# Optimization experiments

Hardware: AMD Instinct MI355X
Metric: run time of the kernel (lower is better)

The kernel has to match this reference:

```python
"""Two-layer hybrid decoder trunk.

Each layer has three pre-RMSNorm residual sub-layers:
  1. parallel head-group token mixer (Hymba-style): one combined input projection whose
     columns are partitioned among three mixers, all reading the same normalised input:
       A) stick-breaking attention (8 heads x 64, strictly causal, no positional encoding)
       B) chunked spatial-gating MLP (gMLP SGU, 4 channel groups x 64, causal 128x128 per chunk)
       C) gated linear attention (GLA, 4 heads, dk=32, dv=64, low-rank data-dependent gate)
     the three group outputs are concatenated (512+256+256 = 1024) into one output projection.
  2. cross-attention (4 heads) into 256 fixed memory tokens.
  3. PEER product-key expert retrieval FFN (16384 single-neuron experts, 8 heads, top-16).
A final RMSNorm is applied to the residual stream.

Inputs : x (BATCH, SEQ, D_MODEL) float32, mem (BATCH, 256, D_MODEL) float32, per-layer
         parameters stacked on a leading DEPTH axis.
Output : (BATCH, SEQ, D_MODEL)
"""
import jax, jax.numpy as jnp
from jax import lax
import numpy as np

D_MODEL = 1024
BATCH = 16
SEQ = 2048
DEPTH = 2

N_MEM = 256
EPS = 1e-6

SB_HEADS = 8
SB_HEAD_DIM = 64
SB_WIDTH = SB_HEADS * SB_HEAD_DIM
SB_BLOCK = 128
SG_GROUPS = 4
SG_GROUP_DIM = 64
SG_WIDTH = SG_GROUPS * SG_GROUP_DIM
SG_CHUNK = 128
GLA_HEADS = 4
GLA_DK = 32
GLA_DV = 64
GLA_KEY_WIDTH = GLA_HEADS * GLA_DK
GLA_WIDTH = GLA_HEADS * GLA_DV
GLA_GATE_RANK = 16
GLA_TAU = 16.0
GLA_CHUNK = 128

MIX_WIDTH = SB_WIDTH + SG_WIDTH + GLA_WIDTH
IN_SPLITS = [SB_WIDTH, SB_WIDTH, SB_WIDTH,
             SG_WIDTH, SG_WIDTH,
             GLA_KEY_WIDTH, GLA_KEY_WIDTH,
             GLA_WIDTH, GLA_WIDTH,
             GLA_GATE_RANK]
IN_WIDTH = sum(IN_SPLITS)

X_HEADS = 4
X_HEAD_DIM = D_MODEL // X_HEADS

PEER_HEADS = 8
PEER_KEYS = 128
PEER_N = PEER_KEYS * PEER_KEYS
PEER_DQ = 128
PEER_TOPK = 16
PEER_TOKENS = 128


def rmsnorm(x, gain):
    xf = x.astype(jnp.float32)
    y = xf * lax.rsqrt(jnp.mean(xf * xf, axis=-1, keepdims=True) + EPS)
    return (y * gain.astype(jnp.float32)).astype(x.dtype)


def stick_breaking_attention(q, k, v):
    S = q.shape[2]
    scale = SB_HEAD_DIM ** -0.5
    outs = []
    for start in range(0, S, SB_BLOCK):
        end = start + SB_BLOCK
        kb, vb = k[:, :, :end], v[:, :, :end]
        z = jnp.einsum('bhtd,bhsd->bhts', q[:, :, start:end], kb).astype(jnp.float32) * scale
        t_pos = start + jnp.arange(SB_BLOCK)[:, None]
        s_pos = jnp.arange(end)[None, :]
        mask = s_pos < t_pos
        log_not = jnp.where(mask, jax.nn.log_sigmoid(-z), 0.0)
        later = lax.cumsum(log_not, axis=3, reverse=True) - log_not
        w = jnp.where(mask, jnp.exp(jax.nn.log_sigmoid(z) + later), 0.0)
        outs.append(jnp.einsum('bhts,bhsd->bhtd', w.astype(vb.dtype), vb))
    return jnp.concatenate(outs, axis=2)


def spatial_gating(u, v, v_gain, w_s, b_s):
    B, S, _ = u.shape
    u = jax.nn.gelu(u)
    v = rmsnorm(jax.nn.gelu(v), v_gain)
    v = v.reshape(B, S // SG_CHUNK, SG_CHUNK, SG_GROUPS, SG_GROUP_DIM)
    causal = jnp.tril(jnp.ones((SG_CHUNK, SG_CHUNK), dtype=bool))
    w = jnp.where(causal, w_s, jnp.zeros_like(w_s))
    mixed = jnp.einsum('gts,bcsgd->bctgd', w, v) + b_s.T[:, :, None]
    return u * mixed.reshape(B, S, SG_WIDTH)


def gated_linear_attention(q, k, v, log_a):
    B, H, S, dk = q.shape
    dv = v.shape[-1]
    n = S // GLA_CHUNK

    def chunks(t):
        t = t.astype(jnp.float32).reshape(B, H, n, GLA_CHUNK, t.shape[-1])
        return jnp.moveaxis(t, 2, 0)

    qc = chunks(q) * dk ** -0.5
    kc, vc, gc = chunks(k), chunks(v), chunks(log_a)
    causal = jnp.tril(jnp.ones((GLA_CHUNK, GLA_CHUNK), dtype=bool))[:, :, None]

    def step(state, inp):
        qi, ki, vi, gi = inp
        b = jnp.cumsum(gi, axis=2)
        o_inter = jnp.einsum('bhtk,bhkv->bhtv', qi * jnp.exp(b), state)
        diff = b[:, :, :, None, :] - b[:, :, None, :, :]
        decay = jnp.exp(jnp.where(causal, diff, -jnp.inf))
        scores = jnp.einsum('bhtk,bhsk,bhtsk->bhts', qi, ki, decay)
        o_intra = jnp.einsum('bhts,bhsv->bhtv', scores, vi)
        b_end = b[:, :, -1:, :]
        state = (jnp.exp(b_end[:, :, 0, :, None]) * state
                 + jnp.einsum('bhsk,bhsv->bhkv', ki * jnp.exp(b_end - b), vi))
        return state, o_inter + o_intra

    state0 = jnp.zeros((B, H, dk, dv), jnp.float32)
    _, o = lax.scan(step, state0, (qc, kc, vc, gc))
    o = jnp.moveaxis(o, 0, 2).reshape(B, H, S, dv)
    return o.astype(v.dtype)


def hybrid_mixer(h, w_in, sg_v_gain, sg_w_spatial, sg_b_spatial,
                 gla_w_gate, gla_b_gate, gla_out_gain, w_out):
    B, S, _ = h.shape
    proj = h @ w_in
    offsets = np.cumsum(IN_SPLITS)[:-1].tolist()
    sb_q, sb_k, sb_v, sg_u, sg_v, g_q, g_k, g_v, g_o, g_a = jnp.split(proj, offsets, axis=-1)

    def heads(t, n_heads):
        return t.reshape(B, S, n_heads, -1).transpose(0, 2, 1, 3)

    y_sb = stick_breaking_attention(heads(sb_q, SB_HEADS), heads(sb_k, SB_HEADS), heads(sb_v, SB_HEADS))
    y_sb = y_sb.transpose(0, 2, 1, 3).reshape(B, S, SB_WIDTH)

    y_sg = spatial_gating(sg_u, sg_v, sg_v_gain, sg_w_spatial, sg_b_spatial)

    log_a = jax.nn.log_sigmoid((g_a @ gla_w_gate + gla_b_gate).astype(jnp.float32)) / GLA_TAU
    y_gla = gated_linear_attention(heads(g_q, GLA_HEADS), heads(g_k, GLA_HEADS),
                                   heads(g_v, GLA_HEADS), heads(log_a, GLA_HEADS))
    y_gla = y_gla.transpose(0, 2, 1, 3)
    y_gla = rmsnorm(y_gla, gla_out_gain.reshape(GLA_HEADS, GLA_DV)).reshape(B, S, GLA_WIDTH)
    y_gla = y_gla * jax.nn.silu(g_o)

    return jnp.concatenate([y_sb, y_sg, y_gla], axis=-1) @ w_out


def memory_cross_attention(h, mem, mem_gain, w_q, w_kv, w_o):
    B, S, D = h.shape
    m = rmsnorm(mem, mem_gain)
    q = (h @ w_q).reshape(B, S, X_HEADS, X_HEAD_DIM)
    k, v = jnp.split(m @ w_kv, 2, axis=-1)
    k = k.reshape(B, -1, X_HEADS, X_HEAD_DIM)
    v = v.reshape(B, -1, X_HEADS, X_HEAD_DIM)
    s = jnp.einsum('bthd,bmhd->bhtm', q, k).astype(jnp.float32) * X_HEAD_DIM ** -0.5
    p = jax.nn.softmax(s, axis=-1).astype(v.dtype)
    o = jnp.einsum('bhtm,bmhd->bthd', p, v).reshape(B, S, D)
    return o @ w_o


def peer_ffn(h, w_q, sub_keys, expert_u, expert_v):
    B, S, D = h.shape
    tokens = h.reshape(-1, PEER_TOKENS, D)

    def block(xt):
        T = xt.shape[0]
        q = (xt @ w_q).reshape(T, PEER_HEADS, 2, PEER_DQ // 2)
        scores = jnp.einsum('thpd,hpnd->thpn', q, sub_keys).astype(jnp.float32)
        s_top, i_top = lax.top_k(scores, PEER_TOPK)
        cand = s_top[:, :, 0, :, None] + s_top[:, :, 1, None, :]
        cand_idx = i_top[:, :, 0, :, None] * PEER_KEYS + i_top[:, :, 1, None, :]
        c_s, c_i = lax.top_k(cand.reshape(T, PEER_HEADS, -1), PEER_TOPK)
        idx = jnp.take_along_axis(cand_idx.reshape(T, PEER_HEADS, -1), c_i, axis=-1)
        g = jax.nn.softmax(c_s, axis=-1).astype(xt.dtype)
        act = jax.nn.gelu(jnp.einsum('td,thkd->thk', xt, expert_u[idx]))
        return jnp.einsum('thk,thkd->td', g * act, expert_v[idx])

    return lax.map(block, tokens).reshape(B, S, D)


def setup_inputs(seed: int = 0) -> dict:
    key = jax.random.key(seed)
    ks = jax.random.split(key, 22)
    L, D = DEPTH, D_MODEL

    def nrm(k, shape, scale):
        return jax.random.normal(k, shape, jnp.float32) * scale

    def gain(k, shape):
        return 1.0 + 0.05 * jax.random.normal(k, shape, jnp.float32)

    return {
        'x': nrm(ks[0], (BATCH, SEQ, D), 1.0),
        'mem': nrm(ks[1], (BATCH, N_MEM, D), 1.0),
        'norm_mix': gain(ks[2], (L, D)),
        'w_in': nrm(ks[3], (L, D, IN_WIDTH), D ** -0.5),
        'sg_v_gain': gain(ks[4], (L, SG_WIDTH)),
        'sg_w_spatial': nrm(ks[5], (L, SG_GROUPS, SG_CHUNK, SG_CHUNK), SG_CHUNK ** -0.5),
        'sg_b_spatial': gain(ks[6], (L, SG_GROUPS, SG_CHUNK)),
        'gla_w_gate': nrm(ks[7], (L, GLA_GATE_RANK, GLA_KEY_WIDTH), GLA_GATE_RANK ** -0.5),
        'gla_b_gate': gain(ks[8], (L, GLA_KEY_WIDTH)),
        'gla_out_gain': gain(ks[9], (L, GLA_WIDTH)),
        'w_out': nrm(ks[10], (L, MIX_WIDTH, D), MIX_WIDTH ** -0.5),
        'norm_mem': gain(ks[11], (L, D)),
        'mem_gain': gain(ks[12], (L, D)),
        'w_cq': nrm(ks[13], (L, D, D), D ** -0.5),
        'w_ckv': nrm(ks[14], (L, D, 2 * D), D ** -0.5),
        'w_co': nrm(ks[15], (L, D, D), D ** -0.5),
        'norm_ffn': gain(ks[16], (L, D)),
        'peer_w_q': nrm(ks[17], (L, D, PEER_HEADS * PEER_DQ), D ** -0.5),
        'peer_sub_keys': nrm(ks[18], (L, PEER_HEADS, 2, PEER_KEYS, PEER_DQ // 2), (PEER_DQ // 2) ** -0.5),
        'peer_u': nrm(ks[19], (L, PEER_N, D), D ** -0.5),
        'peer_v': nrm(ks[20], (L, PEER_N, D), (PEER_HEADS * PEER_TOPK) ** -0.5),
        'final_gain': gain(ks[21], (D,)),
    }


def reference(x, mem, norm_mix, w_in, sg_v_gain, sg_w_spatial, sg_b_spatial,
              gla_w_gate, gla_b_gate, gla_out_gain, w_out, norm_mem, mem_gain,
              w_cq, w_ckv, w_co, norm_ffn, peer_w_q, peer_sub_keys, peer_u, peer_v,
              final_gain):
    for l in range(DEPTH):
        h = rmsnorm(x, norm_mix[l])
        x = x + hybrid_mixer(h, w_in[l], sg_v_gain[l], sg_w_spatial[l], sg_b_spatial[l],
                             gla_w_gate[l], gla_b_gate[l], gla_out_gain[l], w_out[l])
        h = rmsnorm(x, norm_mem[l])
        x = x + memory_cross_attention(h, mem, mem_gain[l], w_cq[l], w_ckv[l], w_co[l])
        h = rmsnorm(x, norm_ffn[l])
        x = x + peer_ffn(h, peer_w_q[l], peer_sub_keys[l], peer_u[l], peer_v[l])
    return rmsnorm(x, final_gain)
```

## Files before the change

kernel.hip:

```cpp
#include <hip/hip_runtime.h>
#include <hip/hip_cooperative_groups.h>
#include <cstdio>
#include <cstdint>
#include <cmath>
namespace cg = cooperative_groups;

#ifndef PHMASK
#define PHMASK 0xFFFF
#endif
#define EN(n) (((PHMASK) >> (n)) & 1)
#ifndef PROBE_REP_K
#define PROBE_REP_K (-2)
#endif
#ifndef MK_ONE_LAUNCH
#define MK_ONE_LAUNCH 1
#endif

#define LAS __attribute__((address_space(3)))
typedef unsigned short bf16_t;
typedef short bf16x8 __attribute__((ext_vector_type(8)));
typedef short s16x4 __attribute__((ext_vector_type(4)));
typedef short v4i16_t __attribute__((ext_vector_type(4)));
typedef float f32x4 __attribute__((ext_vector_type(4)));
typedef float f32x2 __attribute__((ext_vector_type(2)));
// ... 799 lines not shown
#pragma unroll
    for (int i = 0; i < N; ++i) *(LAS u32x4*)(d + (I0 + i) * 16 * XA_PITCH) = v[i];
}
DI void xattn_unit(const Frame& F, const bf16_t* CQ, const bf16_t* Kl, const bf16_t* VTl, bf16_t* O, int pm, int h) {
    LAS char* img = (LAS char*)F.lds;
    const int lane = F.lane, r32 = lane & 31, hh = lane >> 5, b = pm >> 3;
    const size_t tok = (size_t)pm * 256 + F.wave * 32 + r32;
    { u32x4 sk[16]; xattn_load<1024, 0, 16>(Kl + (size_t)b * 256 * 1024 + h * 256, F.tid, sk); xattn_store<0, 16>(img, F.tid, sk); }
    const bf16_t* qrow = CQ + tok * 1024 + h * 256 + 8 * hh;
    bf16x8 qn = *(const bf16x8*)qrow;
    LDS_SYNC();
    u32x4 sv0[8]; xattn_load<256, 0, 8>(VTl + (size_t)(b * 4 + h) * 256 * 256, F.tid, sv0);
    f32x16 acc[8];
#pragma unroll
    for (int kb = 0; kb < 8; ++kb)
#pragma unroll
        for (int r = 0; r < 16; ++r) acc[kb][r] = 0.f;
#pragma unroll 1
    for (int ks = 0; ks < 16; ++ks) {
        const bf16x8 q = qn;
        qn = *(const bf16x8*)(qrow + 16 * (ks < 15 ? ks + 1 : ks));
        const LAS char* kp = img + r32 * XA_PITCH + (16 * ks + 8 * hh) * 2;
#pragma unroll
        for (int kb = 0; kb < 8; ++kb) acc[kb] = MFMA32(*(LAS const bf16x8*)(kp + kb * 32 * XA_PITCH), q, acc[kb]);
    }
    float mx = -INFINITY;
#pragma unroll
    for (int kb = 0; kb < 8; ++kb)
#pragma unroll
        for (int r = 0; r < 16; ++r) mx = fmaxf(mx, acc[kb][r]);
    mx = fmaxf(mx, __shfl_xor(mx, 32));
    float sum = 0.f;
#pragma unroll
    for (int kb = 0; kb < 8; ++kb)
#pragma unroll
        for (int r = 0; r < 16; ++r) { const float p = fexp2(acc[kb][r] - mx); acc[kb][r] = p; sum += p; }
    sum += __shfl_xor(sum, 32);
    const float inv = 1.0f / sum;
    bf16x8 pf[8][2];
#pragma unroll
    for (int kb = 0; kb < 8; ++kb) {
        pf[kb][0] = pack8(acc[kb][0], acc[kb][1], acc[kb][2], acc[kb][3], acc[kb][4], acc[kb][5], acc[kb][6], acc[kb][7]);
        pf[kb][1] = pack8(acc[kb][8], acc[kb][9], acc[kb][10], acc[kb][11], acc[kb][12], acc[kb][13], acc[kb][14], acc[kb][15]);
    }
    LDS_SYNC();
    { u32x4 sv1[8]; xattn_load<256, 8, 8>(VTl + (size_t)(b * 4 + h) * 256 * 256, F.tid, sv1); xattn_store<0, 8>(img, F.tid, sv0); xattn_store<8, 8>(img, F.tid, sv1); }
    LDS_SYNC();
    bf16_t* orow = O + tok * 1024 + h * 256 + 4 * hh;
#pragma unroll 1
    for (int db = 0; db < 8; ++db) {
        f32x16 o;
#pragma unroll
        for (int r = 0; r < 16; ++r) o[r] = 0.f;
#pragma unroll
        for (int kb = 0; kb < 8; ++kb)
#pragma unroll
            for (int s2 = 0; s2 < 2; ++s2) {
                const LAS char* vp = img + (db * 32 + r32) * XA_PITCH + (32 * kb + 16 * s2 + 4 * hh) * 2;
                const bf16x8 vf = cat8(*(LAS const s16x4*)vp, *(LAS const s16x4*)(vp + 16));
                o = MFMA32(vf, pf[kb][s2], o);
            }
#pragma unroll
        for (int g = 0; g < 4; ++g) { u32x2 w; w.x = cvtpk(o[4 * g] * inv, o[4 * g + 1] * inv); w.y = cvtpk(o[4 * g + 2] * inv, o[4 * g + 3] * inv); *(u32x2*)(orow + 32 * db + 8 * g) = w; }
    }
    LDS_SYNC();
}

DI unsigned key_pack(float v, unsigned tag, unsigned mask) { const unsigned b = __float_as_uint(v); const unsigned mono = b ^ ((unsigned)((int)b >> 31) | 0x80000000u); return (mono & ~mask) | tag; }
DI float key_val(unsigned k, unsigned mask) { const unsigned mono = k & ~mask; const unsigned b = (mono & 0x80000000u) ? (mono ^ 0x80000000u) : ~mono; return __uint_as_float(b); }
#define CE(a, b) do { const unsigned _h = (a) > (b) ? (a) : (b); const unsigned _l = (a) > (b) ? (b) : (a); (a) = _h; (b) = _l; } while (0)
#define SORT16_DESC(v) do { CE(v[0], v[1]); CE(v[2], v[3]); CE(v[0], v[2]); CE(v[1], v[3]); CE(v[1], v[2]); CE(v[4], v[5]); CE(v[6], v[7]); CE(v[4], v[6]); CE(v[5], v[7]); CE(v[5], v[6]); CE(v[0], v[4]); CE(v[2], v[6]); CE(v[2], v[4]); CE(v[1], v[5]); CE(v[3], v[7]); CE(v[3], v[5]); CE(v[1], v[2]); CE(v[3], v[4]); CE(v[5], v[6]); CE(v[8], v[9]); CE(v[10], v[11]); CE(v[8], v[10]); CE(v[9], v[11]); CE(v[9], v[10]); CE(v[12], v[13]); CE(v[14], v[15]); CE(v[12], v[14]); CE(v[13], v[15]); CE(v[13], v[14]); CE(v[8], v[12]); CE(v[10], v[14]); CE(v[10], v[12]); CE(v[9], v[13]); CE(v[11], v[15]); CE(v[11], v[13]); CE(v[9], v[10]); CE(v[11], v[12]); CE(v[13], v[14]); CE(v[0], v[8]); CE(v[4], v[12]); CE(v[4], v[8]); CE(v[2], v[10]); CE(v[6], v[14]); CE(v[6], v[10]); CE(v[2], v[4]); CE(v[6], v[8]); CE(v[10], v[12]); CE(v[1], v[9]); CE(v[5], v[13]); CE(v[5], v[9]); CE(v[3], v[11]); CE(v[7], v[15]); CE(v[7], v[11]); CE(v[3], v[5]); CE(v[7], v[9]); CE(v[11], v[13]); CE(v[1], v[2]); CE(v[3], v[4]); CE(v[5], v[6]); CE(v[7], v[8]); CE(v[9], v[10]); CE(v[11], v[12]); CE(v[13], v[14]); } while (0)
#define BITONIC16_DESC(v) do { CE(v[0], v[8]); CE(v[1], v[9]); CE(v[2], v[10]); CE(v[3], v[11]); CE(v[4], v[12]); CE(v[5], v[13]); CE(v[6], v[14]); CE(v[7], v[15]); CE(v[0], v[4]); CE(v[1], v[5]); CE(v[2], v[6]); CE(v[3], v[7]); CE(v[8], v[12]); CE(v[9], v[13]); CE(v[10], v[14]); CE(v[11], v[15]); CE(v[0], v[2]); CE(v[1], v[3]); CE(v[4], v[6]); CE(v[5], v[7]); CE(v[8], v[10]); CE(v[9], v[11]); CE(v[12], v[14]); CE(v[13], v[15]); CE(v[0], v[1]); CE(v[2], v[3]); CE(v[4], v[5]); CE(v[6], v[7]); CE(v[8], v[9]); CE(v[10], v[11]); CE(v[12], v[13]); CE(v[14], v[15]); } while (0)
#define MERGE_TOP16(T, v) do { _Pragma("unroll") for (int _i = 0; _i < 16; ++_i) T[_i] = T[_i] > v[15 - _i] ? T[_i] : v[15 - _i]; BITONIC16_T(T); } while (0)
DI void bitonic16(unsigned (&v)[16]) { BITONIC16_DESC(v); }
#define BITONIC16_T(T) bitonic16(T)
DI void route_level1(const bf16_t* PQ, const bf16_t* SK  , int tile, int h, int lane, unsigned (&tpk)[2][16]) {
    const int r32 = lane & 31, hh = lane >> 5; const size_t m = (size_t)tile * 32 + r32;
    bf16x8 qfa[2][4];
#pragma unroll
    for (int p = 0; p < 2; ++p)
#pragma unroll
        for (int ks = 0; ks < 4; ++ks) qfa[p][ks] = *(const bf16x8*)(PQ + m * 1024 + h * 128 + p * 64 + 16 * ks + 8 * hh);
    bf16x8 an[4];
#define RT_LOADA(p_, nb_) do { const bf16_t* skp_ = SK + ((size_t)(h * 2 + (p_)) * 128) * 64; _Pragma("unroll") for (int ks_ = 0; ks_ < 4; ++ks_) an[ks_] = *(const bf16x8*)(skp_ + (size_t)((nb_) * 32 + r32) * 64 + 16 * ks_ + 8 * hh); } while (0)
    RT_LOADA(0, 0);
#pragma unroll
    for (int p = 0; p < 2; ++p) {
        unsigned T[16];
#pragma unroll
        for (int i = 0; i < 16; ++i) T[i] = 0u;
#pragma unroll 1
        for (int nb = 0; nb < 4; ++nb) {
            bf16x8 a[4];
#pragma unroll
            for (int ks = 0; ks < 4; ++ks) a[ks] = an[ks];
            if (nb < 3) RT_LOADA(p, nb + 1); else if (p == 0) RT_LOADA(1, 0);
            f32x16 acc;
#pragma unroll
            for (int r = 0; r < 16; ++r) acc[r] = 0.f;
#pragma unroll
            for (int ks = 0; ks < 4; ++ks) acc = MFMA32(a[ks], qfa[p][ks], acc);
            unsigned v[16];
#pragma unroll
            for (int r = 0; r < 16; ++r) v[r] = key_pack(acc[r], (unsigned)(nb * 32 + crow(r, hh)), 127u);
            SORT16_DESC(v);
            MERGE_TOP16(T, v);
        }
        unsigned pv[16];
#pragma unroll
        for (int i = 0; i < 16; ++i) pv[i] = (unsigned)__shfl_xor((int)T[i], 32);
        MERGE_TOP16(T, pv);
#pragma unroll
        for (int i = 0; i < 16; ++i) tpk[p][i] = T[i];
    }
#undef RT_LOADA
}
DI void route_level2(const unsigned (&tpk)[2][16], size_t m, int h, int lane, int* IDX, float* Gw, unsigned* SCL, const LAS unsigned* SCT  , LAS char* scr  ) {
    { u32x4 w0, w1, w2, w3;
#pragma unroll
      for (int q = 0; q < 4; ++q) {
          w0[q] = (tpk[0][4 * q] & 127u) | ((tpk[0][4 * q + 1] & 127u) << 8) | ((tpk[0][4 * q + 2] & 127u) << 16) | ((tpk[0][4 * q + 3] & 127u) << 24);
          w1[q] = (tpk[1][4 * q] & 127u) | ((tpk[1][4 * q + 1] & 127u) << 8) | ((tpk[1][4 * q + 2] & 127u) << 16) | ((tpk[1][4 * q + 3] & 127u) << 24); }
      (void)w2; (void)w3;
      *(LAS u32x4*)(scr + lane * 48) = w0; *(LAS u32x4*)(scr + lane * 48 + 16) = w1; }
    float av[16], bv[16];
#pragma unroll
    for (int i = 0; i < 16; ++i) { av[i] = key_val(tpk[0][i], 127u); bv[i] = key_val(tpk[1][i], 127u); }
    unsigned cv[16];
#pragma unroll
    for (int i = 0; i < 16; ++i) cv[i] = 0u;
#pragma unroll
    for (int i = 0; i < 16; ++i)
#pragma unroll
        for (int jj = 0; jj < 16; ++jj) if ((i + 1) * (jj + 1) <= 16) {
            unsigned x = key_pack(av[i] + bv[jj], (unsigned)(i * 16 + jj), 255u);
#pragma unroll
            for (int pos = (i + 1) * (jj + 1) - 1; pos < 16; ++pos) CE(cv[pos], x);
        }
    const float cmax = key_val(cv[0], 255u);
    float e[16]; float sum = 0.f;
#pragma unroll
    for (int k = 0; k < 16; ++k) { e[k] = fexp2((key_val(cv[k], 255u) - cmax) * LOG2E); sum += e[k]; }
    const float inv = 1.0f / sum;
    int id[16];
#pragma unroll
    for (int k = 0; k < 16; ++k) {
        const unsigned ij = cv[k] & 255u;
        const unsigned n0 = *(LAS const unsigned char*)(scr + lane * 48 + (ij >> 4)), n1 = *(LAS const unsigned char*)(scr + lane * 48 + 16 + (ij & 15u));
        id[k] = (int)(n0 * 128u + n1);
    }
    { int* ip = IDX + m * 128 + h * 16;
#pragma unroll
      for (int k = 0; k < 16; k += 4) *(int4*)(ip + k) = make_int4(id[k], id[k + 1], id[k + 2], id[k + 3]);
      unsigned* sp = SCL + m * 128 + h * 16;
#pragma unroll
      for (int k = 0; k < 16; k += 4) { u32x4 w;
#pragma unroll
          for (int q = 0; q < 4; ++q) w[q] = SCT[id[k + q]];
          *(u32x4*)(sp + k) = w; }
      float* gp = Gw + m * 128 + h * 16;
#pragma unroll
      for (int k = 0; k < 16; k += 4) *(f32x4*)(gp + k) = (f32x4){e[k] * inv, e[k + 1] * inv, e[k + 2] * inv, e[k + 3] * inv}; }
}
DI void route_pair(const bf16_t* PQ, const bf16_t* SK, int* IDX, float* Gw, unsigned* SCL, const LAS unsigned* SCT, int tileA, int h, int lane, LAS char* scr) {
    unsigned tA[2][16], tB[2][16];
    route_level1(PQ, SK, tileA, h, lane, tA);
    route_level1(PQ, SK, tileA + 1, h, lane, tB);
    const bool hi = lane >= 32;
#pragma unroll
    for (int p = 0; p < 2; ++p)
#pragma unroll
        for (int i = 0; i < 16; ++i) tA[p][i] = hi ? tB[p][i] : tA[p][i];
    route_level2(tA, (size_t)(tileA + (hi ? 1 : 0)) * 32 + (lane & 31), h, lane, IDX, Gw, SCL, SCT, scr);
}

#define FP4PAIR(w, bsel) __builtin_amdgcn_cvt_scalef32_pk_f32_fp4((w), 1.0f, (bsel))
typedef __bf16 bf16p_t __attribute__((ext_vector_type(2)));
#define FP4BF(w, bsel) __builtin_amdgcn_cvt_scalef32_pk_bf16_fp4((w), 1.0f, (bsel))
#define DOT2(accf, xw, ub) accf = __builtin_amdgcn_fdot2_f32_bf16(__builtin_bit_cast(bf16p_t, (xw)), (ub), accf, false)
typedef int v8i_t __attribute__((ext_vector_type(8)));
typedef short s16x2_t __attribute__((ext_vector_type(2)));
DI f32x4 mfma_x4u4(const u32x4 a, const u32x4 b, const f32x4 c) {
    const v8i_t aa = {(int)a.x, (int)a.y, (int)a.z, (int)a.w, 0, 0, 0, 0}, bb = {(int)b.x, (int)b.y, (int)b.z, (int)b.w, 0, 0, 0, 0};
    return __builtin_amdgcn_mfma_scale_f32_16x16x128_f8f6f4(aa, bb, c, 4, 4, 0, 0x7F7F7F7F, 0, 0x7F7F7F7F);
}
DI void peer_wave(const Frame& F, const Args& args, bool last, const unsigned char* Ub, const unsigned char* Vb, const unsigned* SCL, const int* IDX, const float* Gw, bf16_t* XB, float* SS) {
    const int lane = F.lane, j16 = lane & 15, kb = lane >> 4;
    LAS unsigned char* xs = F.lds + F.wave * 1536;
    LAS unsigned char* zr = F.lds + NWAVES * 1536;
    { unsigned zz; asm volatile("v_mov_b32 %0, 0" : "=v"(zz)); *(LAS u32x4*)(zr + 16 * lane) = (u32x4){zz, zz, zz, zz}; }
    const LAS unsigned char* xrd = j16 < 3 ? xs + 512 * j16 + 16 * kb : zr;
    constexpr int UPITCH = 528;
    LAS unsigned char* stg = F.lds + 78848 + F.wave * (16 * UPITCH);
    LAS unsigned char* stw = stg + (lane >> 5) * UPITCH + 16 * (lane & 31);
    const LAS unsigned char* strd = stg + j16 * UPITCH + 16 * kb;
    u32x2 A[16], B[16];
    u32x4 UA[8], UB[8];
#define PW_ISSUE(buf, tab, idv, sub) do { _Pragma("unroll") for (int i_ = 0; i_ < 16; ++i_) { const int e_ = __builtin_amdgcn_readlane(idv, (sub) * 16 + i_); buf[i_] = *(const u32x2*)((tab) + (size_t)e_ * 512 + 8 * lane); } } while (0)
#define PU_ISSUE(buf, idv, sub) do { _Pragma("unroll") for (int i_ = 0; i_ < 8; ++i_) { const int e_ = __shfl(idv, (sub) * 16 + 2 * i_ + (lane >> 5)); \
            buf[i_] = *(const u32x4*)(Ub + (size_t)e_ * 512 + 16 * (lane & 31)); } } while (0)
#define PU_DOTS(buf, sub, dreg) do { f32x4 c_ = {0.f, 0.f, 0.f, 0.f}; asm volatile("" ::: "memory"); \
        _Pragma("unroll") for (int i_ = 0; i_ < 8; ++i_) *(LAS u32x4*)(stw + i_ * (2 * UPITCH)) = buf[i_];        \
        _Pragma("unroll") for (int s_ = 0; s_ < 8; ++s_) { const u32x4 xq_ = *(const LAS u32x4*)(xrd + 64 * s_), bq_ = *(const LAS u32x4*)(strd + 64 * s_); c_ = mfma_x4u4(xq_, bq_, c_); } \
        const float dv_ = __shfl(fmaf(c_[2], xs3, fmaf(c_[1], xs2, c_[0] * xs1)), j16); if (kb == (sub)) dreg = dv_; } while (0)
#define PW_ACCUM(buf, cv, sub) do { _Pragma("unroll") for (int i_ = 0; i_ < 16; ++i_) { \
            const float cf_ = __builtin_bit_cast(float, __builtin_amdgcn_readlane(__builtin_bit_cast(int, cv), (sub) * 16 + i_)); const f32x2 cf2_ = {cf_, cf_}; \
            _Pragma("unroll") for (int q_ = 0; q_ < 2; ++q_) { acc[4 * q_] += cf2_ * FP4PAIR(buf[i_][q_], 0); acc[4 * q_ + 1] += cf2_ * FP4PAIR(buf[i_][q_], 1); acc[4 * q_ + 2] += cf2_ * FP4PAIR(buf[i_][q_], 2); acc[4 * q_ + 3] += cf2_ * FP4PAIR(buf[i_][q_], 3); } } } while (0)
    LAS float* cs = (LAS float*)(F.lds + 13312 + F.wave * 8192);
    {
    int m = F.gw;
    u32x4 xa = *(const u32x4*)(XB + (size_t)m * 1024 + 16 * lane), xb = *(const u32x4*)(XB + (size_t)m * 1024 + 16 * lane + 8);
    int id0 = IDX[(size_t)m * 128 + lane], id1 = IDX[(size_t)m * 128 + 64 + lane];
    float g0 = Gw[(size_t)m * 128 + lane], g1 = Gw[(size_t)m * 128 + 64 + lane];
    unsigned sc0 = SCL[(size_t)m * 128 + lane], sc1 = SCL[(size_t)m * 128 + 64 + lane];
    float ssl = lane < 16 ? SS[(size_t)m * 16 + lane] : 0.f;
    PU_ISSUE(UA, id0, 0);
    int it = 0;
#pragma unroll 1
    for (; m < MTOK; m += F.NGW, ++it) {
        unsigned xp[8];
#pragma unroll
        for (int i = 0; i < 4; ++i) { xp[i] = xa[i]; xp[4 + i] = xb[i]; }
        PU_ISSUE(UB, id0, 1);
        const int mn = m + F.NGW < MTOK ? m + F.NGW : m;
        const u32x4 nxa = *(const u32x4*)(XB + (size_t)mn * 1024 + 16 * lane), nxb = *(const u32x4*)(XB + (size_t)mn * 1024 + 16 * lane + 8);
        const int nid0 = IDX[(size_t)mn * 128 + lane], nid1 = IDX[(size_t)mn * 128 + 64 + lane];
        const float ng0 = Gw[(size_t)mn * 128 + lane], ng1 = Gw[(size_t)mn * 128 + 64 + lane];
        const unsigned nsc0 = SCL[(size_t)mn * 128 + lane], nsc1 = SCL[(size_t)mn * 128 + 64 + lane];
        const float nssl = lane < 16 ? SS[(size_t)mn * 16 + lane] : 0.f;
        float xs1, xs2, xs3;
        {
          float xr_[16]; float am = 0.f;
#pragma unroll
          for (int i = 0; i < 8; ++i) { xr_[2 * i] = bflo(xp[i]); xr_[2 * i + 1] = bfhi(xp[i]); am = fmaxf(am, fmaxf(fabsf(xr_[2 * i]), fabsf(xr_[2 * i + 1]))); }
          am = wave_max(am);
          int eb = (int)((__builtin_bit_cast(unsigned, am) >> 23) & 0xFFu); eb = eb < 40 ? 40 : eb;
          xs1 = __builtin_bit_cast(float, (unsigned)(eb - 1) << 23); xs2 = xs1 * 0.25f; xs3 = xs1 * 0.03125f;
#pragma unroll
          for (int t = 0; t < 3; ++t) {
              const float sc_ = t == 0 ? xs1 : t == 1 ? xs2 : xs3;
              u32x2 w;
#pragma unroll
              for (int hw = 0; hw < 2; ++hw) {
                  unsigned ww = 0;
                  ww = __builtin_amdgcn_cvt_scalef32_pk_fp4_f32(ww, xr_[8 * hw + 0], xr_[8 * hw + 1], sc_, 0); ww = __builtin_amdgcn_cvt_scalef32_pk_fp4_f32(ww, xr_[8 * hw + 2], xr_[8 * hw + 3], sc_, 1);
                  ww = __builtin_amdgcn_cvt_scalef32_pk_fp4_f32(ww, xr_[8 * hw + 4], xr_[8 * hw + 5], sc_, 2); ww = __builtin_amdgcn_cvt_scalef32_pk_fp4_f32(ww, xr_[8 * hw + 6], xr_[8 * hw + 7], sc_, 3);
                  w[hw] = ww;
                  if (t < 2) {
                      const f32x2 q0 = __builtin_amdgcn_cvt_scalef32_pk_f32_fp4(ww, sc_, 0), q1 = __builtin_amdgcn_cvt_scalef32_pk_f32_fp4(ww, sc_, 1), q2 = __builtin_amdgcn_cvt_scalef32_pk_f32_fp4(ww, sc_, 2), q3 = __builtin_amdgcn_cvt_scalef32_pk_f32_fp4(ww, sc_, 3);
                      xr_[8 * hw + 0] -= q0.x; xr_[8 * hw + 1] -= q0.y; xr_[8 * hw + 2] -= q1.x; xr_[8 * hw + 3] -= q1.y; xr_[8 * hw + 4] -= q2.x; xr_[8 * hw + 5] -= q2.y; xr_[8 * hw + 6] -= q3.x; xr_[8 * hw + 7] -= q3.y;
                  }
              }
              *(LAS u32x2*)(xs + 512 * t + 8 * lane) = w;
          }
        }
        const float rstd = 1.0f / sqrtf(wave_sum(ssl) * (1.0f / 1024.0f) + EPS);
        float d0 = 0.f, d1 = 0.f;
        PU_DOTS(UA, 0, d0); PU_ISSUE(UA, id0, 2);
        PU_DOTS(UB, 1, d0); PU_ISSUE(UB, id0, 3);
        PU_DOTS(UA, 2, d0); PU_ISSUE(UA, id1, 0);
        PU_DOTS(UB, 3, d0); PU_ISSUE(UB, id1, 1);
        PU_DOTS(UA, 0, d1); PU_ISSUE(UA, id1, 2);
        PU_DOTS(UB, 1, d1); PU_ISSUE(UB, id1, 3);
        PU_DOTS(UA, 2, d1); PU_ISSUE(UA, nid0, 0);
        PU_DOTS(UB, 3, d1);
        const float c0 = g0 * gelu_tanh(d0 * (bflo(sc0) * rstd)) * bfhi(sc0), c1 = g1 * gelu_tanh(d1 * (bflo(sc1) * rstd)) * bfhi(sc1);
        cs[it * 128 + lane] = c0; cs[it * 128 + 64 + lane] = c1;
        xa = nxa; xb = nxb; id0 = nid0; id1 = nid1; g0 = ng0; g1 = ng1; sc0 = nsc0; sc1 = nsc1; ssl = nssl;
    }
    }
    {
    int m = F.gw;
    u32x4 xa = *(const u32x4*)(XB + (size_t)m * 1024 + 16 * lane), xb = *(const u32x4*)(XB + (size_t)m * 1024 + 16 * lane + 8);
    int id0 = IDX[(size_t)m * 128 + lane], id1 = IDX[(size_t)m * 128 + 64 + lane];
    PW_ISSUE(A, Vb, id0, 0);
    int it = 0;
#pragma unroll 1
    for (; m < MTOK; m += F.NGW, ++it) {
        unsigned xp[8];
#pragma unroll
        for (int i = 0; i < 4; ++i) { xp[i] = xa[i]; xp[4 + i] = xb[i]; }
        const float c0 = cs[it * 128 + lane], c1 = cs[it * 128 + 64 + lane];
        const int mn = m + F.NGW < MTOK ? m + F.NGW : m;
        const u32x4 nxa = *(const u32x4*)(XB + (size_t)mn * 1024 + 16 * lane), nxb = *(const u32x4*)(XB + (size_t)mn * 1024 + 16 * lane + 8);
        const int nid0 = IDX[(size_t)mn * 128 + lane], nid1 = IDX[(size_t)mn * 128 + 64 + lane];
        f32x2 acc[8];
#pragma unroll
        for (int q = 0; q < 8; ++q) acc[q] = (f32x2){0.f, 0.f};
        PW_ISSUE(B, Vb, id0, 1); PW_ACCUM(A, c0, 0);
        PW_ISSUE(A, Vb, id0, 2); PW_ACCUM(B, c0, 1);
        PW_ISSUE(B, Vb, id0, 3); PW_ACCUM(A, c0, 2);
        PW_ISSUE(A, Vb, id1, 0); PW_ACCUM(B, c0, 3);
        PW_ISSUE(B, Vb, id1, 1); PW_ACCUM(A, c1, 0);
        PW_ISSUE(A, Vb, id1, 2); PW_ACCUM(B, c1, 1);
        PW_ISSUE(B, Vb, id1, 3); PW_ACCUM(A, c1, 2);
        PW_ISSUE(A, Vb, nid0, 0); PW_ACCUM(B, c1, 3);
        float xo[16]; float s = 0.f;
#pragma unroll
        for (int q = 0; q < 8; ++q) { xo[2 * q] = bflo(xp[q]) + acc[q].x; xo[2 * q + 1] = bfhi(xp[q]) + acc[q].y; }
        if (!last) {
            u32x4 w0, w1;
#pragma unroll
            for (int q = 0; q < 4; ++q) { w0[q] = cvtpk(xo[2 * q], xo[2 * q + 1]); w1[q] = cvtpk(xo[8 + 2 * q], xo[8 + 2 * q + 1]);
                s += (bflo(w0[q]) * bflo(w0[q]) + bfhi(w0[q]) * bfhi(w0[q])) + (bflo(w1[q]) * bflo(w1[q]) + bfhi(w1[q]) * bfhi(w1[q])); }
            s = wave_sum(s);
            *(u32x4*)(XB + (size_t)m * 1024 + 16 * lane) = w0; *(u32x4*)(XB + (size_t)m * 1024 + 16 * lane + 8) = w1;
            if (lane < 16) SS[(size_t)m * 16 + lane] = lane == 0 ? s : 0.f;
        } else {
#pragma unroll
            for (int q = 0; q < 16; ++q) s += xo[q] * xo[q];
            s = wave_sum(s);
            const float rf = 1.0f / sqrtf(s * (1.0f / 1024.0f) + EPS); const float* fg = INP(I_FINAL_G) + 16 * lane; float* xr = F.X + (size_t)m * 1024 + 16 * lane;
#pragma unroll
            for (int q = 0; q < 4; ++q) { const f32x4 gq = *(const f32x4*)(fg + 4 * q); *(f32x4*)(xr + 4 * q) = (f32x4){xo[4 * q], xo[4 * q + 1], xo[4 * q + 2], xo[4 * q + 3]} * rf * gq; }
        }
        xa = nxa; xb = nxb; id0 = nid0; id1 = nid1;
    }
    }
#undef PW_ISSUE
#undef PU_ISSUE
#undef PU_DOTS
#undef PW_ACCUM
}

constexpr int PPL = 7;
constexpr int NPHASE = 1 + DEPTH * PPL;
__global__ void __launch_bounds__(NTHR, 2) trunk_fwd(Args args) {
    extern __shared__ __attribute__((aligned(16))) unsigned char lds_raw[];
    Frame F;
    F.lds = (LAS unsigned char*)lds_raw;
    F.tid = threadIdx.x; F.lane = F.tid & 63; F.wave = __builtin_amdgcn_readfirstlane(F.tid >> 6);
    F.bx = blockIdx.x; F.gw = F.bx * NWAVES + F.wave;
    F.X = args.out; F.ws = args.ws;
    const int lo = args.ph_lo, hi = args.ph_hi;
#if MK_ONE_LAUNCH
    volatile LAS unsigned* bst = (volatile LAS unsigned*)(F.lds + LDS_BYTES - 64);
    if (F.tid < 16) bst[F.tid] = 0u;
    __syncthreads();
    const XcdBarrier gbar = xcd_barrier_post((unsigned*)(args.ws + WS_CTL) + 4096, bst);
    cg::this_grid().sync();
#endif
#define REFRESH() int t_ = threadIdx.x; asm volatile("" : "+v"(t_)); F.tid = t_; F.lane = t_ & 63; F.wave = __builtin_amdgcn_readfirstlane(t_ >> 6); \
    F.gw = F.bx * NWAVES + F.wave; size_t z_ = 0; asm volatile("" : "+s"(z_)); unsigned char* ws = args.ws + z_; F.ws = ws; \
    bf16_t* XB = (bf16_t*)(ws + WS_XB); float* SS = (float*)(ws + WS_SS); bf16_t* YC = (bf16_t*)(ws + WS_YCAT); bf16_t* PROJ = (bf16_t*)(ws + WS_PROJ); \
    bf16_t* CQ = PROJ; bf16_t* PP = (bf16_t*)(ws + WS_PROJ + 64 * MiB); int* IDX = (int*)(ws + WS_PROJ + 64 * MiB); float* GW = (float*)(ws + WS_PROJ + 80 * MiB); \
    bf16_t* Wl = (bf16_t*)(ws + WS_W + l * W_LAYER); bf16_t* Kl = (bf16_t*)(ws + WS_KMEM + (size_t)l * 16 * MiB); bf16_t* VTl = Kl + (size_t)4096 * 1024; \
    (void)XB; (void)SS; (void)YC; (void)PROJ; (void)CQ; (void)PP; (void)IDX; (void)GW; (void)Wl; (void)Kl; (void)VTl;
#pragma unroll 1
    for (int ph = lo; ph < hi; ++ph) {
        const int l = ph == 0 ? 0 : (ph - 1) / PPL, k = ph == 0 ? -1 : (ph - 1) % PPL;
        for (int rep = 0; rep < ((k == PROBE_REP_K) ? 2 : 1); ++rep) {
        if (rep) { WG_SYNC(); xcd_barrier(gbar); }
        switch (k) {
        case -1: if (EN(0)) { REFRESH(); p0_prologue(F, args); } break;
        case 0: case 3: case 5: if (EN(1)) {
            REFRESH();
            if (k == 0 && l == 0) {
#pragma unroll 1
                for (int l2 = 0; l2 < DEPTH; ++l2) {
                    bf16_t* W2 = (bf16_t*)(ws + WS_W + l2 * W_LAYER); bf16_t* K2 = (bf16_t*)(ws + WS_KMEM + (size_t)l2 * 16 * MiB);
                    pg8::Gemm g{(const bf16_t*)(ws + WS_MEMB), W2 + W_CKV / 2, 1024, 1024, 1024}; pg8::StaticOrder S; S.init(MMEM, 2048, F.G, (F.bx + 128 * l2) % F.G, 1024, 1024);
                    pg8::EpiKV E{K2, K2 + (size_t)4096 * 1024, (const float*)(ws + WS_RSTDM)};
                    pg8::gemm_phase<pg8::EpiKV, pg8::StaticOrder, true>(F.lds, g, S, E);
                }
            }
            const bf16_t* Bt = Wl + (k == 0 ? W_IN : k == 3 ? W_CQ : W_PQ) / 2; const int N = k == 0 ? NPROJ : 1024, ldc = k == 0 ? LDP : 1024;
            pg8::Gemm g{XB, Bt, 1024, 1024, 1024}; pg8::StaticOrder S; S.init(MTOK, N, F.G, F.bx, 1024, 1024);
            pg8::EpiBf16 E{k == 0 ? PROJ : CQ, ldc, SS, k == 3 ? 0.0625f * LOG2E : 1.0f, ldc};
            pg8::gemm_phase<pg8::EpiBf16, pg8::StaticOrder, true>(F.lds, g, S, E);
            if (k == 3) {
                pg8::Unit u;
                for (int i = 0; S.next(i, u); ++i) xattn_unit(F, CQ, Kl, VTl, YC, u.pm, u.pn);
            } else if (k == 5) {
                const bf16_t* SK = (const bf16_t*)(ws + WS_SUBK) + (size_t)l * 8 * 2 * 128 * 64;
                LAS unsigned* SCT = (LAS unsigned*)(F.lds + 65536);
                { const u32x4* src = (const u32x4*)(ws + WS_TAB + 32 * MiB + (size_t)l * 65536);
                  for (int i = F.tid; i < 4096; i += NTHR) *(LAS u32x4*)((LAS char*)SCT + 16 * i) = src[i];
                  LDS_SYNC(); }
                LAS char* scr = (LAS char*)F.lds + F.wave * 8192;
                pg8::Unit u;
                for (int i = 0; S.next(i, u); ++i)
                    route_pair(CQ, SK, IDX, GW, (unsigned*)(ws + WS_PROJ + 96 * MiB), SCT, u.pm * 8 + 2 * (F.wave & 3), 2 * u.pn + (F.wave >> 2), F.lane, scr);
            }
        } break;
        case 1: {
            REFRESH();
            if (F.bx < 64) { if (EN(2)) gla_chain(F, args, l, F.bx >> 2, F.bx & 3, PROJ, YC); }
            else {
                if (l == 0) {
                    const int wv = (F.bx - 64) * NWAVES + F.wave, nwv = (F.G - 64) * NWAVES;
                    transpose_list(F, args, (LAS float*)(F.lds + F.wave * 16384), wv, nwv, 1);
                    convert_tables(F, args, 0, wv, nwv); convert_tables(F, args, 1, wv, nwv);
                    WG_SYNC();
                }
                if (EN(3)) { for (int u = F.bx - 64; u < 256; u += F.G - 64) sgu_unit(F, args, l, u >> 4, u & 15, PROJ, YC); }
            }
            if (EN(4)) { LAS char* vl = (LAS char*)F.lds + F.wave * 8192; unsigned* ctr = (unsigned*)(ws + WS_CTL) + 15360 + 64 * l;
                for (;;) { int u0 = 0; if (F.lane == 0) u0 = (int)atomicAdd(ctr, 2u); u0 = __builtin_amdgcn_readfirstlane(u0); if (u0 >= BATCH * 8 * 32) break;
                    for (int u = u0; u < u0 + 2; ++u) sb_unit2(PROJ, YC, u >> 8, (u >> 5) & 7, u & 31, vl, F.lane); } }
        } break;
        case 2: case 4: if (EN(5)) {
            REFRESH();
            pg8::Gemm g{YC, Wl + (k == 2 ? W_OUT : W_CO) / 2, 1024, 1024, 1024}; pg8::StaticOrder S; S.init(MTOK, 1024, F.G, F.bx, 1024, 1024);
            pg8::EpiResid E{XB, SS};
            pg8::gemm_phase<pg8::EpiResid, pg8::StaticOrder, true>(F.lds, g, S, E);
        } break;
        default: if (EN(12)) {
            REFRESH();
            const unsigned char* Ub = ws + WS_TAB + (size_t)l * 16 * MiB; const unsigned char* Vb = Ub + 8 * MiB;
            peer_wave(F, args, l == DEPTH - 1, Ub, Vb, (const unsigned*)(ws + WS_PROJ + 96 * MiB), IDX, GW, XB, SS);
        } break;
        }
        }
        WG_SYNC();
#if MK_ONE_LAUNCH
        if (ph + 1 < hi) xcd_barrier(gbar);
#endif
    }
#undef REFRESH
}

extern "C" void kernel_launch(void* const* d_in, const int* in_sizes, int n_in, void* d_out, int out_size, void* d_ws, size_t ws_size, hipStream_t stream) {
    static int grid = 0;
    if (grid == 0) {
        if (n_in != 22 || out_size != MTOK * DM || ws_size < WS_END) { fprintf(stderr, "kernel_launch: unexpected problem (n_in %d out %d ws %zu)\n", n_in, out_size, ws_size); grid = -1; return; }
        int dev = 0, cus = 0, per_cu = 0;
        if (hipGetDevice(&dev) != hipSuccess || hipDeviceGetAttribute(&cus, hipDeviceAttributeMultiprocessorCount, dev) != hipSuccess) { grid = -1; return; }
        if (hipFuncSetAttribute((const void*)trunk_fwd, hipFuncAttributeMaxDynamicSharedMemorySize, LDS_BYTES) != hipSuccess) { fprintf(stderr, "kernel_launch: hipFuncSetAttribute failed\n"); grid = -1; return; }
        if (hipOccupancyMaxActiveBlocksPerMultiprocessor(&per_cu, (const void*)trunk_fwd, NTHR, LDS_BYTES) != hipSuccess || per_cu < 1) { fprintf(stderr, "kernel_launch: occupancy query says %d\n", per_cu); (void)hipGetLastError(); grid = -1; return; }
        if (cus * per_cu < GRID) { fprintf(stderr, "kernel_launch: built for a %d-workgroup resident grid, this device holds %d\n", GRID, cus * per_cu); grid = -1; return; }
        grid = GRID;
    }
    if (grid < 0) return;
    Args a{};
    for (int i = 0; i < 22; ++i) a.in[i] = (const float*)d_in[i];
    a.out = (float*)d_out; a.ws = (unsigned char*)d_ws;
#if MK_ONE_LAUNCH
    if (hipMemsetAsync((char*)d_ws + WS_CTL, 0, 65536, stream) != hipSuccess) { fprintf(stderr, "kernel_launch: memset of the control words failed\n"); return; }
    a.ph_lo = 0; a.ph_hi = NPHASE;
    void* kargs[] = {&a};
    hipError_t e = hipLaunchCooperativeKernel((const void*)trunk_fwd, dim3(grid), dim3(NTHR), kargs, LDS_BYTES, stream);
    if (e != hipSuccess) fprintf(stderr, "cooperative launch failed: %s (grid %d)\n", hipGetErrorString(e), grid);
#else
    for (int p = 0; p < NPHASE; ++p) { a.ph_lo = p; a.ph_hi = p + 1; hipLaunchKernelGGL(trunk_fwd, dim3(grid), dim3(NTHR), LDS_BYTES, stream, a); }
#endif
}
```

Baseline: 2.566 ms.

## Fuse PEER routing into PEER phase and overlap with U-stream via LDS flags

Moves product-key routing out of the query-GEMM phase and into the PEER phase itself. Two waves per workgroup route later token tiles while the other waves start the U-expert dot products, synchronised through LDS tile-ready counters and an atomic work queue. Per-expert scale values are now read from the global table instead of being precomputed into a workspace buffer. The c coefficients move from LDS to a global workspace, and the V pass reads them back after a workgroup barrier. This removes a separate routing pass and its table copy, at the cost of spin-waiting, global-memory traffic for the coefficients, and a token-to-workgroup mapping that is fixed by the grid size.

```diff
diff --git a/kernel.hip b/kernel.hip
--- a/kernel.hip
+++ b/kernel.hip
@@ -975,12 +975,13 @@
     { int* ip = IDX + m * 128 + h * 16;
 #pragma unroll
       for (int k = 0; k < 16; k += 4) *(int4*)(ip + k) = make_int4(id[k], id[k + 1], id[k + 2], id[k + 3]);
+      if (SCT != nullptr) {
       unsigned* sp = SCL + m * 128 + h * 16;
 #pragma unroll
       for (int k = 0; k < 16; k += 4) { u32x4 w;
 #pragma unroll
           for (int q = 0; q < 4; ++q) w[q] = SCT[id[k + q]];
-          *(u32x4*)(sp + k) = w; }
+          *(u32x4*)(sp + k) = w; } }
       float* gp = Gw + m * 128 + h * 16;
 #pragma unroll
       for (int k = 0; k < 16; k += 4) *(f32x4*)(gp + k) = (f32x4){e[k] * inv, e[k + 1] * inv, e[k + 2] * inv, e[k + 3] * inv}; }
@@ -995,6 +996,18 @@
 #pragma unroll
         for (int i = 0; i < 16; ++i) tA[p][i] = hi ? tB[p][i] : tA[p][i];
     route_level2(tA, (size_t)(tileA + (hi ? 1 : 0)) * 32 + (lane & 31), h, lane, IDX, Gw, SCL, SCT, scr);
+}
+
+DI void route_heads(const bf16_t* PQ, const bf16_t* SK, int* IDX, float* Gw, int tile, int ha, int lane, LAS char* scr) {
+    unsigned tA[2][16], tB[2][16];
+    route_level1(PQ, SK, tile, ha, lane, tA);
+    route_level1(PQ, SK, tile, ha + 1, lane, tB);
+    const bool hi = lane >= 32;
+#pragma unroll
+    for (int p = 0; p < 2; ++p)
+#pragma unroll
+        for (int i = 0; i < 16; ++i) tA[p][i] = hi ? tB[p][i] : tA[p][i];
+    route_level2(tA, (size_t)tile * 32 + (lane & 31), hi ? ha + 1 : ha, lane, IDX, Gw, nullptr, nullptr, scr);
 }
 
 #define FP4PAIR(w, bsel) __builtin_amdgcn_cvt_scalef32_pk_f32_fp4((w), 1.0f, (bsel))
@@ -1007,50 +1020,52 @@
     const v8i_t aa = {(int)a.x, (int)a.y, (int)a.z, (int)a.w, 0, 0, 0, 0}, bb = {(int)b.x, (int)b.y, (int)b.z, (int)b.w, 0, 0, 0, 0};
     return __builtin_amdgcn_mfma_scale_f32_16x16x128_f8f6f4(aa, bb, c, 4, 4, 0, 0x7F7F7F7F, 0, 0x7F7F7F7F);
 }
-DI void peer_wave(const Frame& F, const Args& args, bool last, const unsigned char* Ub, const unsigned char* Vb, const unsigned* SCL, const int* IDX, const float* Gw, bf16_t* XB, float* SS) {
+constexpr int PJ_NR = 2;
+constexpr int PJ_XS = 0, PJ_ZR = NWAVES * 1536, PJ_STG = PJ_ZR + 1024, PJ_UPITCH = 528, PJ_SCR = PJ_STG + NWAVES * 16 * PJ_UPITCH;
+constexpr int PJ_FLG = PJ_SCR + PJ_NR * 3072;
+static_assert(PJ_FLG + 32 <= LDS_BYTES - 64, "PEER phase LDS map");
+static_assert(8 * 3072 <= NWAVES * 16 * PJ_UPITCH, "tile 0's routing scratch borrows the staging images");
+#define PJ_TOK(t_) ((size_t)(F.bx + GRID * ((t_) >> 5)) * 32 + ((t_) & 31))
+DI void pj_wait_tile(const Frame& F, int tile) {
+    volatile LAS unsigned* fl = (volatile LAS unsigned*)(F.lds + PJ_FLG);
+    const unsigned need = tile == 0 ? (unsigned)NWAVES : (unsigned)PJ_NR;
+    while (fl[tile] < need) __builtin_amdgcn_s_sleep(2);
+    asm volatile("" ::: "memory");
+}
+DI int pj_pop(const Frame& F) { int v = 0; if (F.lane == 0) v = (int)__atomic_fetch_add((LAS unsigned*)(F.lds + PJ_FLG) + 4, 1u, __ATOMIC_RELAXED); return __builtin_amdgcn_readfirstlane(v); }
+DI void peer_u_stream(const Frame& F, const unsigned char* Ub, const unsigned* SCTg, const int* IDX, const float* Gw, const bf16_t* XB, const float* SS, int uw, float* cs) {
     const int lane = F.lane, j16 = lane & 15, kb = lane >> 4;
-    LAS unsigned char* xs = F.lds + F.wave * 1536;
-    LAS unsigned char* zr = F.lds + NWAVES * 1536;
+    LAS unsigned char* xs = F.lds + PJ_XS + uw * 1536;
+    LAS unsigned char* zr = F.lds + PJ_ZR;
     { unsigned zz; asm volatile("v_mov_b32 %0, 0" : "=v"(zz)); *(LAS u32x4*)(zr + 16 * lane) = (u32x4){zz, zz, zz, zz}; }
     const LAS unsigned char* xrd = j16 < 3 ? xs + 512 * j16 + 16 * kb : zr;
-    constexpr int UPITCH = 528;
-    LAS unsigned char* stg = F.lds + 78848 + F.wave * (16 * UPITCH);
+    constexpr int UPITCH = PJ_UPITCH;
+    LAS unsigned char* stg = F.lds + PJ_STG + uw * (16 * UPITCH);
     LAS unsigned char* stw = stg + (lane >> 5) * UPITCH + 16 * (lane & 31);
     const LAS unsigned char* strd = stg + j16 * UPITCH + 16 * kb;
-    u32x2 A[16], B[16];
     u32x4 UA[8], UB[8];
-#define PW_ISSUE(buf, tab, idv, sub) do { _Pragma("unroll") for (int i_ = 0; i_ < 16; ++i_) { const int e_ = __builtin_amdgcn_readlane(idv, (sub) * 16 + i_); buf[i_] = *(const u32x2*)((tab) + (size_t)e_ * 512 + 8 * lane); } } while (0)
 #define PU_ISSUE(buf, idv, sub) do { _Pragma("unroll") for (int i_ = 0; i_ < 8; ++i_) { const int e_ = __shfl(idv, (sub) * 16 + 2 * i_ + (lane >> 5)); \
             buf[i_] = *(const u32x4*)(Ub + (size_t)e_ * 512 + 16 * (lane & 31)); } } while (0)
 #define PU_DOTS(buf, sub, dreg) do { f32x4 c_ = {0.f, 0.f, 0.f, 0.f}; asm volatile("" ::: "memory"); \
         _Pragma("unroll") for (int i_ = 0; i_ < 8; ++i_) *(LAS u32x4*)(stw + i_ * (2 * UPITCH)) = buf[i_];        \
         _Pragma("unroll") for (int s_ = 0; s_ < 8; ++s_) { const u32x4 xq_ = *(const LAS u32x4*)(xrd + 64 * s_), bq_ = *(const LAS u32x4*)(strd + 64 * s_); c_ = mfma_x4u4(xq_, bq_, c_); } \
         const float dv_ = __shfl(fmaf(c_[2], xs3, fmaf(c_[1], xs2, c_[0] * xs1)), j16); if (kb == (sub)) dreg = dv_; } while (0)
-#define PW_ACCUM(buf, cv, sub) do { _Pragma("unroll") for (int i_ = 0; i_ < 16; ++i_) { \
-            const float cf_ = __builtin_bit_cast(float, __builtin_amdgcn_readlane(__builtin_bit_cast(int, cv), (sub) * 16 + i_)); const f32x2 cf2_ = {cf_, cf_}; \
-            _Pragma("unroll") for (int q_ = 0; q_ < 2; ++q_) { acc[4 * q_] += cf2_ * FP4PAIR(buf[i_][q_], 0); acc[4 * q_ + 1] += cf2_ * FP4PAIR(buf[i_][q_], 1); acc[4 * q_ + 2] += cf2_ * FP4PAIR(buf[i_][q_], 2); acc[4 * q_ + 3] += cf2_ * FP4PAIR(buf[i_][q_], 3); } } } while (0)
-    LAS float* cs = (LAS float*)(F.lds + 13312 + F.wave * 8192);
-    {
-    int m = F.gw;
-    u32x4 xa = *(const u32x4*)(XB + (size_t)m * 1024 + 16 * lane), xb = *(const u32x4*)(XB + (size_t)m * 1024 + 16 * lane + 8);
-    int id0 = IDX[(size_t)m * 128 + lane], id1 = IDX[(size_t)m * 128 + 64 + lane];
-    float g0 = Gw[(size_t)m * 128 + lane], g1 = Gw[(size_t)m * 128 + 64 + lane];
-    unsigned sc0 = SCL[(size_t)m * 128 + lane], sc1 = SCL[(size_t)m * 128 + 64 + lane];
-    float ssl = lane < 16 ? SS[(size_t)m * 16 + lane] : 0.f;
+    int t = pj_pop(F);
+    if (t >= 128) return;
+    pj_wait_tile(F, t >> 5);
+    size_t m = PJ_TOK(t);
+    u32x4 xa = *(const u32x4*)(XB + m * 1024 + 16 * lane), xb = *(const u32x4*)(XB + m * 1024 + 16 * lane + 8);
+    int id0 = IDX[m * 128 + lane], id1 = IDX[m * 128 + 64 + lane];
+    float g0 = Gw[m * 128 + lane], g1 = Gw[m * 128 + 64 + lane];
+    float ssl = lane < 16 ? SS[m * 16 + lane] : 0.f;
     PU_ISSUE(UA, id0, 0);
-    int it = 0;
 #pragma unroll 1
-    for (; m < MTOK; m += F.NGW, ++it) {
+    for (int tnx = 0; t < 128; t = tnx) {
         unsigned xp[8];
 #pragma unroll
         for (int i = 0; i < 4; ++i) { xp[i] = xa[i]; xp[4 + i] = xb[i]; }
         PU_ISSUE(UB, id0, 1);
-        const int mn = m + F.NGW < MTOK ? m + F.NGW : m;
-        const u32x4 nxa = *(const u32x4*)(XB + (size_t)mn * 1024 + 16 * lane), nxb = *(const u32x4*)(XB + (size_t)mn * 1024 + 16 * lane + 8);
-        const int nid0 = IDX[(size_t)mn * 128 + lane], nid1 = IDX[(size_t)mn * 128 + 64 + lane];
-        const float ng0 = Gw[(size_t)mn * 128 + lane], ng1 = Gw[(size_t)mn * 128 + 64 + lane];
-        const unsigned nsc0 = SCL[(size_t)mn * 128 + lane], nsc1 = SCL[(size_t)mn * 128 + 64 + lane];
-        const float nssl = lane < 16 ? SS[(size_t)mn * 16 + lane] : 0.f;
+        const unsigned sc0 = SCTg[id0], sc1 = SCTg[id1];
         float xs1, xs2, xs3;
         {
           float xr_[16]; float am = 0.f;
@@ -1077,6 +1092,14 @@
               *(LAS u32x2*)(xs + 512 * t + 8 * lane) = w;
           }
         }
+        tnx = pj_pop(F);
+        const int tn = tnx < 128 ? tnx : t;
+        pj_wait_tile(F, tn >> 5);
+        const size_t mn = PJ_TOK(tn);
+        const u32x4 nxa = *(const u32x4*)(XB + mn * 1024 + 16 * lane), nxb = *(const u32x4*)(XB + mn * 1024 + 16 * lane + 8);
+        const int nid0 = IDX[mn * 128 + lane], nid1 = IDX[mn * 128 + 64 + lane];
+        const float ng0 = Gw[mn * 128 + lane], ng1 = Gw[mn * 128 + 64 + lane];
+        const float nssl = lane < 16 ? SS[mn * 16 + lane] : 0.f;
         const float rstd = 1.0f / sqrtf(wave_sum(ssl) * (1.0f / 1024.0f) + EPS);
         float d0 = 0.f, d1 = 0.f;
         PU_DOTS(UA, 0, d0); PU_ISSUE(UA, id0, 2);
@@ -1088,25 +1111,35 @@
         PU_DOTS(UA, 2, d1); PU_ISSUE(UA, nid0, 0);
         PU_DOTS(UB, 3, d1);
         const float c0 = g0 * gelu_tanh(d0 * (bflo(sc0) * rstd)) * bfhi(sc0), c1 = g1 * gelu_tanh(d1 * (bflo(sc1) * rstd)) * bfhi(sc1);
-        cs[it * 128 + lane] = c0; cs[it * 128 + 64 + lane] = c1;
-        xa = nxa; xb = nxb; id0 = nid0; id1 = nid1; g0 = ng0; g1 = ng1; sc0 = nsc0; sc1 = nsc1; ssl = nssl;
-    }
-    }
-    {
-    int m = F.gw;
-    u32x4 xa = *(const u32x4*)(XB + (size_t)m * 1024 + 16 * lane), xb = *(const u32x4*)(XB + (size_t)m * 1024 + 16 * lane + 8);
-    int id0 = IDX[(size_t)m * 128 + lane], id1 = IDX[(size_t)m * 128 + 64 + lane];
+        m = PJ_TOK(t); cs[m * 128 + lane] = c0; cs[m * 128 + 64 + lane] = c1;
+        xa = nxa; xb = nxb; id0 = nid0; id1 = nid1; g0 = ng0; g1 = ng1; ssl = nssl;
+    }
+#undef PU_ISSUE
+#undef PU_DOTS
+}
+DI void peer_v_pass(const Frame& F, const Args& args, bool last, const unsigned char* Vb, const int* IDX, bf16_t* XB, float* SS, const float* csw) {
+    const int lane = F.lane;
+    u32x2 A[16], B[16];
+#define PW_ISSUE(buf, tab, idv, sub) do { _Pragma("unroll") for (int i_ = 0; i_ < 16; ++i_) { const int e_ = __builtin_amdgcn_readlane(idv, (sub) * 16 + i_); buf[i_] = *(const u32x2*)((tab) + (size_t)e_ * 512 + 8 * lane); } } while (0)
+#define PW_ACCUM(buf, cv, sub) do { _Pragma("unroll") for (int i_ = 0; i_ < 16; ++i_) { \
+            const float cf_ = __builtin_bit_cast(float, __builtin_amdgcn_readlane(__builtin_bit_cast(int, cv), (sub) * 16 + i_)); const f32x2 cf2_ = {cf_, cf_}; \
+            _Pragma("unroll") for (int q_ = 0; q_ < 2; ++q_) { acc[4 * q_] += cf2_ * FP4PAIR(buf[i_][q_], 0); acc[4 * q_ + 1] += cf2_ * FP4PAIR(buf[i_][q_], 1); acc[4 * q_ + 2] += cf2_ * FP4PAIR(buf[i_][q_], 2); acc[4 * q_ + 3] += cf2_ * FP4PAIR(buf[i_][q_], 3); } } } while (0)
+#define PV_TOK(t_) ((size_t)(F.bx + GRID * ((t_) >> 5)) * 32 + ((t_) & 31))
+    const int t0 = F.wave * 16;
+    size_t m = PV_TOK(t0);
+    u32x4 xa = *(const u32x4*)(XB + m * 1024 + 16 * lane), xb = *(const u32x4*)(XB + m * 1024 + 16 * lane + 8);
+    int id0 = IDX[m * 128 + lane], id1 = IDX[m * 128 + 64 + lane];
     PW_ISSUE(A, Vb, id0, 0);
-    int it = 0;
 #pragma unroll 1
-    for (; m < MTOK; m += F.NGW, ++it) {
+    for (int it = 0; it < 16; ++it) {
+        m = PV_TOK(t0 + it);
         unsigned xp[8];
 #pragma unroll
         for (int i = 0; i < 4; ++i) { xp[i] = xa[i]; xp[4 + i] = xb[i]; }
-        const float c0 = cs[it * 128 + lane], c1 = cs[it * 128 + 64 + lane];
-        const int mn = m + F.NGW < MTOK ? m + F.NGW : m;
-        const u32x4 nxa = *(const u32x4*)(XB + (size_t)mn * 1024 + 16 * lane), nxb = *(const u32x4*)(XB + (size_t)mn * 1024 + 16 * lane + 8);
-        const int nid0 = IDX[(size_t)mn * 128 + lane], nid1 = IDX[(size_t)mn * 128 + 64 + lane];
+        const float c0 = csw[m * 128 + lane], c1 = csw[m * 128 + 64 + lane];
+        const size_t mn = PV_TOK(t0 + (it < 15 ? it + 1 : it));
+        const u32x4 nxa = *(const u32x4*)(XB + mn * 1024 + 16 * lane), nxb = *(const u32x4*)(XB + mn * 1024 + 16 * lane + 8);
+        const int nid0 = IDX[mn * 128 + lane], nid1 = IDX[mn * 128 + 64 + lane];
         f32x2 acc[8];
 #pragma unroll
         for (int q = 0; q < 8; ++q) acc[q] = (f32x2){0.f, 0.f};
@@ -1139,10 +1172,8 @@
         }
         xa = nxa; xb = nxb; id0 = nid0; id1 = nid1;
     }
-    }
+#undef PV_TOK
 #undef PW_ISSUE
-#undef PU_ISSUE
-#undef PU_DOTS
 #undef PW_ACCUM
 }
 
@@ -1194,16 +1225,6 @@
             if (k == 3) {
                 pg8::Unit u;
                 for (int i = 0; S.next(i, u); ++i) xattn_unit(F, CQ, Kl, VTl, YC, u.pm, u.pn);
-            } else if (k == 5) {
-                const bf16_t* SK = (const bf16_t*)(ws + WS_SUBK) + (size_t)l * 8 * 2 * 128 * 64;
-                LAS unsigned* SCT = (LAS unsigned*)(F.lds + 65536);
-                { const u32x4* src = (const u32x4*)(ws + WS_TAB + 32 * MiB + (size_t)l * 65536);
-                  for (int i = F.tid; i < 4096; i += NTHR) *(LAS u32x4*)((LAS char*)SCT + 16 * i) = src[i];
-                  LDS_SYNC(); }
-                LAS char* scr = (LAS char*)F.lds + F.wave * 8192;
-                pg8::Unit u;
-                for (int i = 0; S.next(i, u); ++i)
-                    route_pair(CQ, SK, IDX, GW, (unsigned*)(ws + WS_PROJ + 96 * MiB), SCT, u.pm * 8 + 2 * (F.wave & 3), 2 * u.pn + (F.wave >> 2), F.lane, scr);
             }
         } break;
         case 1: {
@@ -1231,7 +1252,30 @@
         default: if (EN(12)) {
             REFRESH();
             const unsigned char* Ub = ws + WS_TAB + (size_t)l * 16 * MiB; const unsigned char* Vb = Ub + 8 * MiB;
-            peer_wave(F, args, l == DEPTH - 1, Ub, Vb, (const unsigned*)(ws + WS_PROJ + 96 * MiB), IDX, GW, XB, SS);
+            const bf16_t* SK = (const bf16_t*)(ws + WS_SUBK) + (size_t)l * 8 * 2 * 128 * 64;
+            const unsigned* SCTg = (const unsigned*)(ws + WS_TAB + 32 * MiB + (size_t)l * 65536);
+            float* cs = (float*)(ws + WS_PROJ + 96 * MiB);
+            if (F.tid < 8) ((volatile LAS unsigned*)(F.lds + PJ_FLG))[F.tid] = 0u;
+            LDS_SYNC();
+            {
+                unsigned tA[2][16];
+                route_level1(CQ, SK, F.bx, F.wave, F.lane, tA);
+                route_level2(tA, (size_t)F.bx * 32 + (F.lane & 31), F.wave, F.lane, IDX, GW, nullptr, nullptr, (LAS char*)F.lds + PJ_STG + F.wave * 3072);
+                asm volatile("s_waitcnt vmcnt(0)" ::: "memory");
+                if (F.lane == 0) __atomic_fetch_add((LAS unsigned*)(F.lds + PJ_FLG), 1u, __ATOMIC_RELAXED);
+            }
+            if (F.wave < PJ_NR) {
+#pragma unroll 1
+                for (int st = 1; st < 4; ++st) {
+#pragma unroll 1
+                    for (int hq = 0; hq < 2; ++hq) route_heads(CQ, SK, IDX, GW, F.bx + GRID * st, 4 * F.wave + 2 * hq, F.lane, (LAS char*)F.lds + PJ_SCR + F.wave * 3072);
+                    asm volatile("s_waitcnt vmcnt(0)" ::: "memory");
+                    if (F.lane == 0) __atomic_fetch_add((LAS unsigned*)(F.lds + PJ_FLG) + st, 1u, __ATOMIC_RELAXED);
+                }
+            }
+            peer_u_stream(F, Ub, SCTg, IDX, GW, XB, SS, F.wave, cs);
+            WG_SYNC();
+            peer_v_pass(F, args, l == DEPTH - 1, Vb, IDX, XB, SS, cs);
         } break;
         }
         }
```

Result: faster. 2.504 ms (-2.4%).
